# Kernel optimization log

Hardware: AMD Instinct MI355X
Metric: run time of the kernel (lower is better)

The kernel has to match this reference:

```python
import math
import jax, jax.numpy as jnp
from jax import lax
import numpy as np

D_MODEL = 2048
BATCH = 4
SEQ = 4096
DEPTH = 2

CTX_LEN = 256
GRID_W = 64
NORM_EPS = 1e-6

HY_WIDTH = D_MODEL
HY_EMB = 33
HY_BANDS = (HY_EMB - 1) // 2
HY_FILTER_HIDDEN = 64
HY_FAST_DECAY_PCT = 0.3
HY_SLOW_DECAY_PCT = 1.5
HY_DECAY_TARGET = 1e-2

RET_HEADS = 8
RET_QK_DIM = D_MODEL // RET_HEADS
RET_V_DIM = 2 * D_MODEL // RET_HEADS
RET_QK_WIDTH = RET_HEADS * RET_QK_DIM
RET_V_WIDTH = RET_HEADS * RET_V_DIM
RET_CHUNK = 128
ROPE_BASE = 10000.0

SPLIT_SIZES = (RET_QK_WIDTH, RET_QK_WIDTH, RET_V_WIDTH, RET_V_WIDTH, 3 * HY_WIDTH, HY_WIDTH, 2 * D_MODEL)
IN_WIDTH = sum(SPLIT_SIZES)
ADA_WIDTH = 3 * D_MODEL


def rmsnorm(x, g):
    xf = x.astype(jnp.float32)
    y = xf * lax.rsqrt(jnp.mean(xf * xf, axis=-1, keepdims=True) + NORM_EPS)
    return (y * g.astype(jnp.float32)).astype(x.dtype)


def ada_modulation(cond, ada_w, ada_b):
    mod = jax.nn.silu(cond) @ ada_w + ada_b
    return jnp.split(mod, 3, axis=-1)


def short_conv(u, w, b):
    L = u.shape[1]
    up = jnp.pad(u, ((0, 0), (1, 1), (0, 0)))
    return up[:, 0:L] * w[0] + up[:, 1:L + 1] * w[1] + up[:, 2:L + 2] * w[2] + b


def hyena_filters(L, w1, b1, w2, b2, w3, b3, freq, w_out):
    t = jnp.linspace(0.0, 1.0, L, dtype=jnp.float32)[:, None]
    ang = 2.0 * math.pi * jnp.arange(L, dtype=jnp.float32)[:, None] / L
    f = jnp.linspace(1e-4, HY_BANDS - 1, HY_BANDS, dtype=jnp.float32)[None, :]
    z = jnp.concatenate([t, jnp.cos(f * ang), -jnp.sin(f * ang)], axis=-1).astype(w1.dtype)
    h = jnp.sin(freq * (z @ w1 + b1))
    h = jnp.sin(freq * (h @ w2 + b2))
    h = jnp.sin(freq * (h @ w3 + b3))
    h = (h @ w_out).astype(jnp.float32)
    max_decay = math.log(HY_DECAY_TARGET) / HY_FAST_DECAY_PCT
    min_decay = math.log(HY_DECAY_TARGET) / HY_SLOW_DECAY_PCT
    deltas = jnp.abs(jnp.linspace(min_decay, max_decay, HY_WIDTH, dtype=jnp.float32))
    window = jnp.exp(-t * deltas[None, :])
    return h[:, :HY_WIDTH] * window, h[:, HY_WIDTH:] * window


def fft_long_conv(u, hf, hb):
    L, C = hf.shape
    k = jnp.concatenate([hf, jnp.zeros((1, C), jnp.float32), hb[1:][::-1]], axis=0)
    kf = jnp.fft.rfft(k, n=2 * L, axis=0)
    uf = jnp.fft.rfft(u.astype(jnp.float32), n=2 * L, axis=1)
    y = jnp.fft.irfft(uf * kf[None], n=2 * L, axis=1)[:, :L]
    return y.astype(u.dtype)


def to_heads(u, d):
    B, L, _ = u.shape
    return u.reshape(B, L, RET_HEADS, d).transpose(0, 2, 1, 3).astype(jnp.float32)


def rotary_2d(u, row, col):
    dh = u.shape[-1]
    half, quarter = dh // 2, dh // 4
    inv = 1.0 / (ROPE_BASE ** (jnp.arange(quarter, dtype=jnp.float32) / quarter))

    def rot(part, pos):
        a = pos[:, None] * inv[None, :]
        cos, sin = jnp.cos(a), jnp.sin(a)
        p1, p2 = part[..., :quarter], part[..., quarter:]
        return jnp.concatenate([p1 * cos - p2 * sin, p1 * sin + p2 * cos], axis=-1)

    return jnp.concatenate([rot(u[..., :half], row), rot(u[..., half:], col)], axis=-1)


def retention_scan(q, k, v, log_gamma, s0):
    B, H, L, _ = q.shape
    dv = v.shape[-1]
    n = L // RET_CHUNK

    def chunks(u):
        return u.reshape(B, H, n, RET_CHUNK, u.shape[-1]).transpose(2, 0, 1, 3, 4)

    idx = jnp.arange(RET_CHUNK, dtype=jnp.float32)
    lg = log_gamma.astype(jnp.float32)[:, None]
    diff = idx[:, None] - idx[None, :]
    inner_decay = jnp.where(diff >= 0, jnp.exp(lg[:, :, None] * jnp.maximum(diff, 0.0)), 0.0)
    q_decay = jnp.exp(lg * (idx + 1.0))[:, :, None]
    k_decay = jnp.exp(lg * (RET_CHUNK - 1.0 - idx))[:, :, None]
    chunk_decay = jnp.exp(lg * RET_CHUNK)[:, :, None]

    def step(s, blk):
        qi, ki, vi = blk
        scores = jnp.einsum('bhqd,bhkd->bhqk', qi, ki) * inner_decay
        o = jnp.einsum('bhqk,bhkv->bhqv', scores, vi) + jnp.einsum('bhqd,bhdv->bhqv', qi * q_decay, s)
        s = s * chunk_decay + jnp.einsum('bhkd,bhkv->bhdv', ki * k_decay, vi)
        return s, o

    s, o = lax.scan(step, s0, (chunks(q), chunks(k), chunks(v)))
    return o.transpose(1, 2, 0, 3, 4).reshape(B, H, L, dv), s


def head_rmsnorm(o):
    return o * lax.rsqrt(jnp.mean(o * o, axis=-1, keepdims=True) + NORM_EPS)


def mixer(h, rope_pos, s0_f, s0_b, w_in, conv_w, conv_b, f_w1, f_b1, f_w2, f_b2, f_w3, f_b3,
          f_freq, f_wout, hy_bias, log_decay, w_hy_out, w_ret_out, w_o):
    B, L, _ = h.shape
    points = np.cumsum(SPLIT_SIZES)[:-1].tolist()
    q, k, v, ret_gate, hy_in, hy_gate, merge_gate = jnp.split(h @ w_in, points, axis=-1)

    hf, hb = hyena_filters(L, f_w1, f_b1, f_w2, f_b2, f_w3, f_b3, f_freq, f_wout)
    hv, hx0, hx1 = jnp.split(short_conv(hy_in, conv_w, conv_b), 3, axis=-1)
    hv = hv * hx1
    hv = fft_long_conv(hv, hf, hb) + hy_bias * hv
    hy_y = hv * hx0

    q = to_heads(q, RET_QK_DIM)
    k = to_heads(k, RET_QK_DIM) * (RET_QK_DIM ** -0.5)
    v = to_heads(v, RET_V_DIM)
    if rope_pos is not None:
        q = rotary_2d(q, rope_pos[0], rope_pos[1])
        k = rotary_2d(k, rope_pos[0], rope_pos[1])
    o_f, s_f = retention_scan(q, k, v, log_decay[0], s0_f)
    o_b, s_b = retention_scan(jnp.flip(q, 2), jnp.flip(k, 2), jnp.flip(v, 2), log_decay[1], s0_b)
    o = head_rmsnorm(o_f + jnp.flip(o_b, 2))
    ret_y = o.transpose(0, 2, 1, 3).reshape(B, L, RET_V_WIDTH).astype(h.dtype)

    g_hy, g_ret = jnp.split(merge_gate, 2, axis=-1)
    hy_out = (hy_y * jax.nn.silu(hy_gate)) @ w_hy_out
    ret_out = (ret_y * jax.nn.silu(ret_gate)) @ w_ret_out
    out = (jax.nn.sigmoid(g_hy) * hy_out + jax.nn.sigmoid(g_ret) * ret_out) @ w_o
    return out, s_f, s_b


def context_states(h_ctx, w_in, log_decay):
    kv = h_ctx @ w_in[:, RET_QK_WIDTH:2 * RET_QK_WIDTH + RET_V_WIDTH]
    k, v = jnp.split(kv, [RET_QK_WIDTH], axis=-1)
    k = to_heads(k, RET_QK_DIM) * (RET_QK_DIM ** -0.5)
    v = to_heads(v, RET_V_DIM)
    L = k.shape[2]
    pos = jnp.arange(L, dtype=jnp.float32)
    w_f = jnp.exp(log_decay[0][:, None] * (L - 1.0 - pos))
    w_b = jnp.exp(log_decay[1][:, None] * pos)
    s_f = jnp.einsum('bhld,hl,bhlv->bhdv', k, w_f, v)
    s_b = jnp.einsum('bhld,hl,bhlv->bhdv', k, w_b, v)
    return s_f, s_b


def setup_inputs(seed: int = 0) -> dict:
    key = jax.random.key(seed)
    ks = jax.random.split(key, 24)
    f32 = jnp.float32

    def nrm(k, shape, s):
        return jax.random.normal(k, shape, f32) * s

    base_decay = np.log(-np.log(1.0 - 2.0 ** (-5.0 - np.arange(RET_HEADS)))).astype(np.float32)
    return {
        "x": nrm(ks[0], (BATCH, SEQ, D_MODEL), 1.0),
        "c": nrm(ks[1], (BATCH, D_MODEL), 1.0),
        "ctx": nrm(ks[2], (BATCH, CTX_LEN, D_MODEL), 1.0),
        "c_ctx": nrm(ks[3], (D_MODEL,), 1.0),
        "ln_g": 1.0 + nrm(ks[4], (DEPTH, D_MODEL), 0.02),
        "ada_w": nrm(ks[5], (DEPTH, D_MODEL, ADA_WIDTH), 0.5 * D_MODEL ** -0.5),
        "ada_b": nrm(ks[6], (DEPTH, ADA_WIDTH), 0.02),
        "w_in": nrm(ks[7], (DEPTH, D_MODEL, IN_WIDTH), D_MODEL ** -0.5),
        "hy_conv_w": nrm(ks[8], (DEPTH, 3, 3 * HY_WIDTH), 3.0 ** -0.5),
        "hy_conv_b": nrm(ks[9], (DEPTH, 3 * HY_WIDTH), 0.02),
        "hy_filt_w1": nrm(ks[10], (DEPTH, HY_EMB, HY_FILTER_HIDDEN), HY_EMB ** -0.5),
        "hy_filt_b1": nrm(ks[11], (DEPTH, HY_FILTER_HIDDEN), 0.02),
        "hy_filt_w2": nrm(ks[12], (DEPTH, HY_FILTER_HIDDEN, HY_FILTER_HIDDEN), HY_FILTER_HIDDEN ** -0.5),
        "hy_filt_b2": nrm(ks[13], (DEPTH, HY_FILTER_HIDDEN), 0.02),
        "hy_filt_w3": nrm(ks[14], (DEPTH, HY_FILTER_HIDDEN, HY_FILTER_HIDDEN), HY_FILTER_HIDDEN ** -0.5),
        "hy_filt_b3": nrm(ks[15], (DEPTH, HY_FILTER_HIDDEN), 0.02),
        "hy_filt_freq": 1.0 + nrm(ks[16], (DEPTH, HY_FILTER_HIDDEN), 0.02),
        "hy_filt_wout": nrm(ks[17], (DEPTH, HY_FILTER_HIDDEN, 2 * HY_WIDTH), 0.2 * HY_FILTER_HIDDEN ** -0.5),
        "hy_bias": nrm(ks[18], (DEPTH, HY_WIDTH), 0.1),
        "ret_decay": jnp.asarray(base_decay)[None, None, :] + nrm(ks[19], (DEPTH, 2, RET_HEADS), 0.01),
        "w_hy_out": nrm(ks[20], (DEPTH, HY_WIDTH, D_MODEL), HY_WIDTH ** -0.5),
        "w_ret_out": nrm(ks[21], (DEPTH, RET_V_WIDTH, D_MODEL), RET_V_WIDTH ** -0.5),
        "w_o": nrm(ks[22], (DEPTH, D_MODEL, D_MODEL), D_MODEL ** -0.5),
        "final_g": 1.0 + nrm(ks[23], (D_MODEL,), 0.02),
    }


def reference(x, c, ctx, c_ctx, ln_g, ada_w, ada_b, w_in, hy_conv_w, hy_conv_b, hy_filt_w1,
              hy_filt_b1, hy_filt_w2, hy_filt_b2, hy_filt_w3, hy_filt_b3, hy_filt_freq,
              hy_filt_wout, hy_bias, ret_decay, w_hy_out, w_ret_out, w_o, final_g):
    B, L, _ = x.shape
    rows = L // GRID_W
    row = jnp.repeat(jnp.arange(rows, dtype=jnp.float32), GRID_W)
    col = jnp.tile(jnp.arange(GRID_W, dtype=jnp.float32), rows)
    zero_state = jnp.zeros((B, RET_HEADS, RET_QK_DIM, RET_V_DIM), jnp.float32)

    for i in range(DEPTH):
        log_decay = -jnp.exp(ret_decay[i].astype(jnp.float32))
        mixer_params = (w_in[i], hy_conv_w[i], hy_conv_b[i], hy_filt_w1[i], hy_filt_b1[i],
                        hy_filt_w2[i], hy_filt_b2[i], hy_filt_w3[i], hy_filt_b3[i],
                        hy_filt_freq[i], hy_filt_wout[i], hy_bias[i], log_decay,
                        w_hy_out[i], w_ret_out[i], w_o[i])

        sh_c, sc_c, g_c = ada_modulation(c_ctx[None, None, :], ada_w[i], ada_b[i])
        h_ctx = rmsnorm(ctx, ln_g[i]) * (1.0 + sc_c) + sh_c
        if i < DEPTH - 1:
            out_c, s_ctx_f, s_ctx_b = mixer(h_ctx, None, zero_state, zero_state, *mixer_params)
            ctx_next = ctx + g_c * out_c
        else:
            s_ctx_f, s_ctx_b = context_states(h_ctx, w_in[i], log_decay)
            ctx_next = ctx

        sh, sc, g = ada_modulation(c[:, None, :], ada_w[i], ada_b[i])
        h = rmsnorm(x, ln_g[i]) * (1.0 + sc) + sh
        out, _, _ = mixer(h, (row, col), s_ctx_f, s_ctx_b, *mixer_params)
        x = x + g * out
        ctx = ctx_next

    return rmsnorm(x, final_g)
```

## Files before the change

### kernel.hip

```cpp
#include <hip/hip_runtime.h>
#include <hip/hip_cooperative_groups.h>
#include <cstdio>
namespace cg = cooperative_groups;
#ifndef PROBE
#define PROBE 0
#endif

typedef unsigned short bf16_t;
typedef short bf16x8 __attribute__((ext_vector_type(8)));
typedef float f32x4 __attribute__((ext_vector_type(4)));
typedef float f32x16 __attribute__((ext_vector_type(16)));
typedef unsigned u32x4 __attribute__((ext_vector_type(4)));
typedef unsigned u32x2 __attribute__((ext_vector_type(2)));
typedef short s16x4 __attribute__((ext_vector_type(4)));
#define DI __device__ __forceinline__

DI int otid(int wid) { int t; asm volatile("v_mbcnt_lo_u32_b32 %0, -1, 0\n\tv_mbcnt_hi_u32_b32 %0, -1, %0" : "=v"(t)); return wid * 64 + t; }
DI float wsum(float v, int lane) {
#pragma unroll
  for (int o = 32; o > 0; o >>= 1) v += __int_as_float(__builtin_amdgcn_ds_bpermute((lane ^ o) << 2, __float_as_int(v)));
  return v; }
DI float bf2f(bf16_t u) { return __uint_as_float(((unsigned)u) << 16); }
typedef __bf16 bf16v2 __attribute__((ext_vector_type(2)));
typedef float f32v2 __attribute__((ext_vector_type(2)));
// ... 284 lines not shown
};
struct EpiG4 {
  static constexpr bool PERM = false, AFTER_DRAIN = false;
  const float* xin; const float* cin; float* xout; float* cout; const float* mod;
  DI void operator()(const f32x4 (&acc)[2][2][4][2], const pg8::Unit& u, int wr, int wc, int fr, int fq) const {
    const int row0 = u.pm * 256 + wr * 64 + fr, col0 = u.pn * 256 + wc * 32 + 4 * fq;
#pragma unroll
    for (int ai = 0; ai < 2; ++ai)
#pragma unroll
      for (int m = 0; m < 4; ++m) { const int row = row0 + ai * 128 + m * 16;
        const float* src; float* dst; const float* gate;
        if (row < NLAT) { src = xin + (size_t)row * 2048; dst = xout + (size_t)row * 2048; gate = mod + (row >> 12) * 6144 + 4096; }
        else { src = cin + (size_t)(row - NLAT) * 2048; dst = cout + (size_t)(row - NLAT) * 2048; gate = mod + 4 * 6144 + 4096; }
#pragma unroll
        for (int bj = 0; bj < 2; ++bj)
#pragma unroll
          for (int n = 0; n < 2; ++n) { const int col = col0 + bj * 128 + n * 16;
            const f32x4 xv = *(const f32x4*)(src + col), gv = *(const f32x4*)(gate + col);
            *(f32x4*)(dst + col) = xv + gv * acc[ai][bj][m][n]; } }
  }
};

__device__ void phase_mod(const Params& p, unsigned char* shm) {
  float* sc = (float*)shm; float* red = sc + 5 * 2048;
  const int tid = otid(p.wid);
  for (int i = tid; i < 5 * 2048; i += 512) { const int j = i >> 11, k = i & 2047; const float v = (j < 4) ? p.c[j * 2048 + k] : p.c_ctx[k]; sc[i] = v / (1.f + expf(-v)); }
  __syncthreads();
  { const int i = blockIdx.x * 512 + tid; if (i < 4096) { const int pos = i >> 6, j = i & 63; const float inv = 1.f / powf(10000.f, (float)j / 64.f); float sn, cn; sincosf((float)pos * inv, &sn, &cn); ((float2*)(p.ws + OFF_CS))[i] = make_float2(cn, sn); } }
  float* mod = (float*)(p.ws + OFF_MOD);
  const int cq = tid & 7, ks = tid >> 3;
  for (int it = blockIdx.x; it < 384; it += gridDim.x) {
    const int l = it / 192, nb = (it % 192) * 32;
    const float* W = p.ada_w + (size_t)l * 2048 * 6144 + nb + cq * 4;
    float acc[5][4];
#pragma unroll
    for (int j = 0; j < 5; ++j) { acc[j][0] = 0.f; acc[j][1] = 0.f; acc[j][2] = 0.f; acc[j][3] = 0.f; }
#pragma unroll 4
    for (int kk = 0; kk < 32; ++kk) { const int k = ks * 32 + kk; const float4 w = *(const float4*)(W + (size_t)k * 6144);
#pragma unroll
      for (int j = 0; j < 5; ++j) { const float s = sc[j * 2048 + k]; acc[j][0] += s * w.x; acc[j][1] += s * w.y; acc[j][2] += s * w.z; acc[j][3] += s * w.w; } }
#pragma unroll
    for (int j = 0; j < 5; ++j)
#pragma unroll
      for (int e = 0; e < 4; ++e) red[ks * 160 + j * 32 + cq * 4 + e] = acc[j][e];
    __syncthreads();
    if (tid < 160) { float s = 0.f; for (int q = 0; q < 64; ++q) s += red[q * 160 + tid]; const int j = tid >> 5, n = nb + (tid & 31); mod[(l * 5 + j) * 6144 + n] = s + p.ada_b[l * 6144 + n]; }
    __syncthreads();
  }
}

__device__ void cvt_group(int wid, const float* W, bf16_t* Wt, int K, int N, int k0, int n0, float scale, float* tile, bool perm) {
  const int tid = otid(wid);
  float4 v[8];
  int nsrc = n0 + (tid & 15) * 4;
  if (perm) { const int pc = (n0 & 255) + (tid & 15) * 4, r = pc & 127; nsrc = (n0 & ~255) + (pc & 128) + (r >> 3) * 4 + 64 * ((r >> 2) & 1); }
#pragma unroll
  for (int q = 0; q < 4; ++q)
#pragma unroll
    for (int rr = 0; rr < 2; ++rr) { const int k = (tid >> 4) + 32 * rr; v[q * 2 + rr] = *(const float4*)(W + (size_t)(k0 + q * 64 + k) * N + nsrc); }
#pragma unroll
  for (int q = 0; q < 4; ++q)
#pragma unroll
    for (int rr = 0; rr < 2; ++rr) { const int k = (tid >> 4) + 32 * rr, n = (tid & 15) * 4; float* t = tile + q * 4160 + k * 65 + n; const float4 x = v[q * 2 + rr]; t[0] = x.x; t[1] = x.y; t[2] = x.z; t[3] = x.w; }
  __syncthreads();
#pragma unroll
  for (int q = 0; q < 4; ++q) { const int n = tid >> 3, k8 = (tid & 7) * 8; const float* t = tile + q * 4160; u32x4 o;
#pragma unroll
    for (int e = 0; e < 4; ++e) o[e] = pk2(t[(k8 + 2 * e) * 65 + n] * scale, t[(k8 + 2 * e + 1) * 65 + n] * scale);
    *(u32x4*)(Wt + (size_t)(n0 + n) * K + k0 + q * 64 + k8) = o; }
  __syncthreads();
}
__device__ void phase_cvt(const Params& p, int l, unsigned char* shm) {
  float* tile = (float*)shm;
  for (int it = blockIdx.x; it < 4096; it += gridDim.x) {
    if (it < 3072) { const int kg = it & 7, n0 = (it >> 3) * 64;
      cvt_group(p.wid, p.w_in + (size_t)l * DM * INW, (bf16_t*)(p.ws + OFF_WTIN), DM, INW, kg * 256, n0, (n0 >= 2048 && n0 < 4096) ? 0.0625f : 1.f, tile, n0 < 4096); }
    else if (it < 3328) { const int e = it - 3072; cvt_group(p.wid, p.w_hy_out + (size_t)l * DM * DM, (bf16_t*)(p.ws + OFF_WTHY), DM, DM, (e & 7) * 256, (e >> 3) * 64, 1.f, tile, false); }
    else if (it < 3840) { const int e = it - 3328; cvt_group(p.wid, p.w_ret_out + (size_t)l * 4096 * DM, (bf16_t*)(p.ws + OFF_WTRET), 4096, DM, (e & 15) * 256, (e >> 4) * 64, 1.f, tile, false); }
    else { const int e = it - 3840; cvt_group(p.wid, p.w_o + (size_t)l * DM * DM, (bf16_t*)(p.ws + OFF_WTO), DM, DM, (e & 7) * 256, (e >> 3) * 64, 1.f, tile, false); }
  }
}

DI void filt_item(const Params& p, int l, int Ls, int T, bool isctx, unsigned char* shm) {
  float* z = (float*)shm; float* ha = z + 17 * 36; float* hb = ha + 17 * 64;
  const int tid = otid(p.wid);
  const float* w1 = p.fw1 + l * 33 * 64; const float* b1 = p.fb1 + l * 64; const float* w2 = p.fw2 + l * 4096; const float* b2 = p.fb2 + l * 64;
  const float* w3 = p.fw3 + l * 4096; const float* b3 = p.fb3 + l * 64; const float* fq = p.ffreq + l * 64; const float* wout = p.fwout + (size_t)l * 64 * 4096;
  float* w1s = z + 2816; float* w2s = w1s + 2112; float* w3s = w2s + 4096;
  { const float4 a0 = ((const float4*)w2)[tid], a1 = ((const float4*)w2)[tid + 512], b0 = ((const float4*)w3)[tid], b1 = ((const float4*)w3)[tid + 512];
    const float4 c0 = ((const float4*)w1)[tid]; float4 c1 = c0; if (tid < 16) c1 = ((const float4*)w1)[tid + 512];
    ((float4*)w2s)[tid] = a0; ((float4*)w2s)[tid + 512] = a1; ((float4*)w3s)[tid] = b0; ((float4*)w3s)[tid + 512] = b1; ((float4*)w1s)[tid] = c0; if (tid < 16) ((float4*)w1s)[tid + 512] = c1; }
  for (int i = tid; i < 17 * 33; i += 512) { const int pl = i / 33, f = i % 33; int pp = T * 16 + pl; if (pp > Ls - 1) pp = Ls - 1;
    float val;
    if (f == 0) val = (float)pp / (float)(Ls - 1);
    else { const int j = (f - 1) & 15; const float fj = 1e-4f + (float)j * ((15.f - 1e-4f) / 15.f); const float ang = 6.283185307179586f * (float)pp / (float)Ls; const float a = fj * ang; val = (f <= 16) ? cosf(a) : -sinf(a); }
    z[pl * 36 + f] = val; }
  __syncthreads();
  for (int idx = tid; idx < 17 * 16; idx += 512) { const int pl = idx >> 4, j0 = (idx & 15) * 4; float a[4] = {0.f, 0.f, 0.f, 0.f};
#pragma unroll 3
    for (int k = 0; k < 33; ++k) { const float v = z[pl * 36 + k]; const float4 w = *(const float4*)(w1s + k * 64 + j0); a[0] += v * w.x; a[1] += v * w.y; a[2] += v * w.z; a[3] += v * w.w; }
#pragma unroll
    for (int e = 0; e < 4; ++e) ha[pl * 64 + j0 + e] = sinf(fq[j0 + e] * (a[e] + b1[j0 + e])); }
  __syncthreads();
  for (int idx = tid; idx < 17 * 16; idx += 512) { const int pl = idx >> 4, j0 = (idx & 15) * 4; float a[4] = {0.f, 0.f, 0.f, 0.f};
#pragma unroll 4
    for (int k = 0; k < 64; ++k) { const float v = ha[pl * 64 + k]; const float4 w = *(const float4*)(w2s + k * 64 + j0); a[0] += v * w.x; a[1] += v * w.y; a[2] += v * w.z; a[3] += v * w.w; }
#pragma unroll
    for (int e = 0; e < 4; ++e) hb[pl * 64 + j0 + e] = sinf(fq[j0 + e] * (a[e] + b2[j0 + e])); }
  __syncthreads();
  for (int idx = tid; idx < 17 * 16; idx += 512) { const int pl = idx >> 4, j0 = (idx & 15) * 4; float a[4] = {0.f, 0.f, 0.f, 0.f};
#pragma unroll 4
    for (int k = 0; k < 64; ++k) { const float v = hb[pl * 64 + k]; const float4 w = *(const float4*)(w3s + k * 64 + j0); a[0] += v * w.x; a[1] += v * w.y; a[2] += v * w.z; a[3] += v * w.w; }
#pragma unroll
    for (int e = 0; e < 4; ++e) ha[pl * 64 + j0 + e] = sinf(fq[j0 + e] * (a[e] + b3[j0 + e])); }
  __syncthreads();
  const int cb = tid * 4;
  const float mind = logf(0.01f) / 1.5f, maxd = logf(0.01f) / 0.3f;
  bf16_t* G = (bf16_t*)(p.ws + OFF_G + (size_t)l * G_LAYER); float* GC = (float*)(p.ws + OFF_GC);
  float delta[4];
#pragma unroll
  for (int cc = 0; cc < 4; ++cc) delta[cc] = fabsf(mind + (float)(cb + cc) * ((maxd - mind) / 2047.f));
#pragma unroll 1
  for (int pgh = 0; pgh < 4; ++pgh) {
    const int pg = pgh >> 1; const bool isb = (pgh & 1) != 0; const int c4 = cb + (isb ? 2048 : 0);
    const int plb = pg * 8;
    float acc[8][4];
#pragma unroll
    for (int e = 0; e < 8; ++e) { acc[e][0] = 0.f; acc[e][1] = 0.f; acc[e][2] = 0.f; acc[e][3] = 0.f; }
    float4 wA[8], wB[8];
#define FILT_LOAD(buf, kb_) do { _Pragma("unroll") for (int j = 0; j < 8; ++j) buf[j] = *(const float4*)(wout + ((kb_) * 8 + j) * 4096 + c4); } while (0)
#define FILT_FMA(buf, kb_) do { _Pragma("unroll") for (int j = 0; j < 8; ++j) { const float4 wa = buf[j]; const int k = (kb_) * 8 + j; \
      _Pragma("unroll") for (int e = 0; e < 8; ++e) { const float h = ha[(plb + e) * 64 + k]; acc[e][0] += h * wa.x; acc[e][1] += h * wa.y; acc[e][2] += h * wa.z; acc[e][3] += h * wa.w; } } } while (0)
    FILT_LOAD(wA, 0);
#pragma unroll 1
    for (int kb = 0; kb < 8; kb += 2) {
      FILT_LOAD(wB, kb + 1);
      asm volatile("" ::: "memory");
      FILT_FMA(wA, kb);
      asm volatile("" ::: "memory");
      if (kb + 2 < 8) FILT_LOAD(wA, kb + 2);
      asm volatile("" ::: "memory");
      FILT_FMA(wB, kb + 1);
      asm volatile("" ::: "memory");
    }
#undef FILT_LOAD
#undef FILT_FMA
    const int pp0 = T * 16 + plb;
#pragma unroll
    for (int e = 0; e < 8; ++e) { const int pp = pp0 + e; const float tt = (float)pp / (float)(Ls - 1);
      if (pp < Ls && !(isb && pp == 0)) {
        float v[4];
#pragma unroll
        for (int cc = 0; cc < 4; ++cc) v[cc] = acc[e][cc] * __expf(-tt * delta[cc]);
        if (!isctx) { const int m = isb ? LOFF + pp : LOFF - pp; u32x2 o; o[0] = pk2(v[0], v[1]); o[1] = pk2(v[2], v[3]); *(u32x2*)(G + (size_t)m * 2048 + cb) = o; }
        else { const int idx = isb ? 256 - pp : 256 + pp;
#pragma unroll
          for (int cc = 0; cc < 4; ++cc) GC[(size_t)(cb + cc) * 512 + idx] = v[cc]; }
      }
    }
  }
  __syncthreads();
}
__device__ void phase_filters(const Params& p, unsigned char* shm) {
  for (int it = blockIdx.x; it < 528; it += gridDim.x) { const bool ic = it >= 512; filt_item(p, ic ? 0 : (it >> 8), ic ? CTXL : SEQ, ic ? it - 512 : (it & 255), ic, shm); }
}

__device__ void phase_norm(const Params& p, int l) {
  const int lane = otid(p.wid) & 63, gw = blockIdx.x * 8 + (otid(p.wid) >> 6), nw = gridDim.x * 8;
  const float* mod = (const float*)(p.ws + OFF_MOD) + (size_t)l * 5 * 6144; const float* lng = p.ln_g + l * 2048;
  bf16_t* H = (bf16_t*)(p.ws + OFF_H);
  for (int r = gw; r < MT; r += nw) {
    const float* src; int j;
    if (r < NLAT) { src = (l == 0 ? p.x : p.out) + (size_t)r * 2048; j = r >> 12; }
    else { src = (l == 0 ? p.ctx : (const float*)(p.ws + OFF_CTXR)) + (size_t)(r - NLAT) * 2048; j = 4; }
    const float* sh = mod + j * 6144; const float* sc = sh + 2048;
    float4 v[8]; float ss = 0.f;
#pragma unroll
    for (int i = 0; i < 8; ++i) { v[i] = *(const float4*)(src + i * 256 + lane * 4); ss += v[i].x * v[i].x + v[i].y * v[i].y + v[i].z * v[i].z + v[i].w * v[i].w; }
    ss = wsum(ss, lane);
    const float rs = rsqrtf(ss * (1.f / 2048.f) + 1e-6f);
#pragma unroll
    for (int i = 0; i < 8; ++i) { const int col = i * 256 + lane * 4; const float4 g = *(const float4*)(lng + col), a = *(const float4*)(sc + col), b = *(const float4*)(sh + col);
      u32x2 o; o[0] = pk2(v[i].x * rs * g.x * (1.f + a.x) + b.x, v[i].y * rs * g.y * (1.f + a.y) + b.y); o[1] = pk2(v[i].z * rs * g.z * (1.f + a.z) + b.z, v[i].w * rs * g.w * (1.f + a.w) + b.w);
      *(u32x2*)(H + (size_t)r * 2048 + col) = o; }
  }
}
__device__ void phase_final(const Params& p) {
  const int lane = otid(p.wid) & 63, gw = blockIdx.x * 8 + (otid(p.wid) >> 6), nw = gridDim.x * 8;
  for (int r = gw; r < NLAT; r += nw) {
    float* src = p.out + (size_t)r * 2048; float4 v[8]; float ss = 0.f;
#pragma unroll
    for (int i = 0; i < 8; ++i) { v[i] = *(const float4*)(src + i * 256 + lane * 4); ss += v[i].x * v[i].x + v[i].y * v[i].y + v[i].z * v[i].z + v[i].w * v[i].w; }
    ss = wsum(ss, lane);
    const float rs = rsqrtf(ss * (1.f / 2048.f) + 1e-6f);
#pragma unroll
    for (int i = 0; i < 8; ++i) { const int col = i * 256 + lane * 4; const float4 g = *(const float4*)(p.final_g + col); float4 o; o.x = v[i].x * rs * g.x; o.y = v[i].y * rs * g.y; o.z = v[i].z * rs * g.z; o.w = v[i].w * rs * g.w; *(float4*)(src + col) = o; }
  }
}

DI void tok_tile(int tk, int& b, int& t0, bool& isctx) { if (tk < 256) { b = tk >> 6; t0 = (tk & 63) * 64; isctx = false; } else { b = (tk - 256) >> 2; t0 = ((tk - 256) & 3) * 64; isctx = true; } }
DI int tok_row(int b, int t, bool isctx) { return isctx ? NLAT + b * CTXL + t : b * SEQ + t; }

__device__ void phase_prep(const Params& p, int l, unsigned char* shm, int mask) {
  const int tid = otid(p.wid), lane = tid & 63;
  unsigned char* reg2 = shm + 32768;
  (void)lane;
  if (mask & 4) { float* in = (float*)reg2;
    bf16_t* ut = (bf16_t*)(reg2 + 3 * 66 * 64 * 4);
    const bf16_t* PHY = (const bf16_t*)(p.ws + OFF_PHY); bf16_t* HV = (bf16_t*)(p.ws + OFF_HV); bf16_t* HX0 = (bf16_t*)(p.ws + OFF_HX0);
    const float* cw = p.conv_w + (size_t)l * 3 * 6144; const float* cb = p.conv_b + (size_t)l * 6144;
    const int nit = ((l == 0) ? 272 : 256) * 32;
    u32x4 pre[4];
#define PC_DECODE(it_) const int tk = (it_) >> 5, c0 = ((it_) & 31) * 64; int b, t0; bool isctx; tok_tile(tk, b, t0, isctx); const int Ls = isctx ? CTXL : SEQ; const int row0 = tok_row(b, t0, isctx);
#define PC_LOAD(it_) do { PC_DECODE(it_) _Pragma("unroll") for (int e = 0; e < 4; ++e) { const int id = tid + 512 * e; const int pi = id / 528, rem = id % 528, rr = rem >> 3, pc = rem & 7; const int t = t0 - 1 + rr; \
        u32x4 v; v[0] = 0u; v[1] = 0u; v[2] = 0u; v[3] = 0u; if (id < 1584 && t >= 0 && t < Ls) v = *(const u32x4*)(PHY + (size_t)(row0 - 1 + rr) * 6144 + pi * 2048 + c0 + pc * 8); pre[e] = v; } } while (0)
    if ((int)blockIdx.x < nit) PC_LOAD((int)blockIdx.x);
    for (int it = blockIdx.x; it < nit; it += gridDim.x) {
      PC_DECODE(it) (void)Ls;
#pragma unroll
      for (int e = 0; e < 4; ++e) { const int id = tid + 512 * e; if (id < 1584) { const int pi = id / 528, rem = id % 528, rr = rem >> 3, pc = rem & 7; const u32x4 v = pre[e];
        float* d = in + (pi * 66 + rr) * 64 + pc * 8;
        *(float4*)d = make_float4(lo2f(v[0]), hi2f(v[0]), lo2f(v[1]), hi2f(v[1])); *(float4*)(d + 4) = make_float4(lo2f(v[2]), hi2f(v[2]), lo2f(v[3]), hi2f(v[3])); } }
      if (it + (int)gridDim.x < nit) PC_LOAD(it + (int)gridDim.x);
      __syncthreads();
      { const int cg8 = (tid & 7) * 8, tok = tid >> 3;
        float cv[3][8];
#pragma unroll
        for (int pi = 0; pi < 3; ++pi) { const float* wp = cw + pi * 2048 + c0 + cg8;
          const float4 ba = *(const float4*)(cb + pi * 2048 + c0 + cg8), bb = *(const float4*)(cb + pi * 2048 + c0 + cg8 + 4);
          cv[pi][0] = ba.x; cv[pi][1] = ba.y; cv[pi][2] = ba.z; cv[pi][3] = ba.w; cv[pi][4] = bb.x; cv[pi][5] = bb.y; cv[pi][6] = bb.z; cv[pi][7] = bb.w;
#pragma unroll
          for (int k = 0; k < 3; ++k) { const float4 wa = *(const float4*)(wp + k * 6144), wb = *(const float4*)(wp + k * 6144 + 4);
            const float* ip = in + (pi * 66 + tok + k) * 64 + cg8; const float4 xa = *(const float4*)ip, xb = *(const float4*)(ip + 4);
            cv[pi][0] += xa.x * wa.x; cv[pi][1] += xa.y * wa.y; cv[pi][2] += xa.z * wa.z; cv[pi][3] += xa.w * wa.w; cv[pi][4] += xb.x * wb.x; cv[pi][5] += xb.y * wb.y; cv[pi][6] += xb.z * wb.z; cv[pi][7] += xb.w * wb.w; } }
        u32x4 hvp, hxp;
#pragma unroll
        for (int e = 0; e < 4; ++e) { hvp[e] = pk2(cv[0][2 * e] * cv[2][2 * e], cv[0][2 * e + 1] * cv[2][2 * e + 1]); hxp[e] = pk2(cv[1][2 * e], cv[1][2 * e + 1]); }
        *(u32x4*)(HV + (size_t)(row0 + tok) * 2048 + c0 + cg8) = hvp; *(u32x4*)(HX0 + (size_t)(row0 + tok) * 2048 + c0 + cg8) = hxp;
#pragma unroll
        for (int e = 0; e < 4; ++e) { ut[(cg8 + 2 * e) * 66 + tok] = (bf16_t)(hvp[e] & 0xffffu); ut[(cg8 + 2 * e + 1) * 66 + tok] = (bf16_t)(hvp[e] >> 16); } }
      __syncthreads();
      { const int c = tid >> 3, pc = tid & 7; u32x4 o;
#pragma unroll
        for (int e = 0; e < 4; ++e) o[e] = (unsigned)ut[c * 66 + pc * 8 + 2 * e] | ((unsigned)ut[c * 66 + pc * 8 + 2 * e + 1] << 16);
        bf16_t* dst = isctx ? (bf16_t*)(p.ws + OFF_UTC) + ((size_t)(c0 + c) * NB + b) * CTXL + t0 + pc * 8 : (bf16_t*)(p.ws + OFF_UT) + ((size_t)(c0 + c) * NB + b) * SEQ + t0 + pc * 8;
        *(u32x4*)dst = o; }
    }
    __syncthreads();
#undef PC_DECODE
#undef PC_LOAD
  }
}

__device__ void phase_post(const Params& p, int l, unsigned char* shm, int mask) {
  const int tid = otid(p.wid), lane = tid & 63;
  const bf16_t* HV = (const bf16_t*)(p.ws + OFF_HV); const bf16_t* HX0 = (const bf16_t*)(p.ws + OFF_HX0); const bf16_t* PHG = (const bf16_t*)(p.ws + OFF_PHG);
  bf16_t* AH = (bf16_t*)(p.ws + OFF_H); const float* hbias = p.hy_bias + l * 2048;
  if (mask & 1) { float* yt = (float*)shm;
    const bf16_t* UT = (const bf16_t*)(p.ws + OFF_UT);
    const int nit = 256 * 32; u32x4 pre;
#define PA_LOAD(it_) do { const int tk_ = (it_) >> 5, c0_ = ((it_) & 31) * 64, b_ = tk_ >> 6, t0_ = (tk_ & 63) * 64; pre = *(const u32x4*)(UT + ((size_t)(c0_ + (tid >> 3)) * NB + b_) * SEQ + t0_ + (tid & 7) * 8); } while (0)
    if ((int)blockIdx.x < nit) PA_LOAD((int)blockIdx.x);
    for (int it = blockIdx.x; it < nit; it += gridDim.x) {
      const int tk = it >> 5, c0 = (it & 31) * 64, b = tk >> 6, t0 = (tk & 63) * 64, row0 = b * SEQ + t0;
      { const int c = tid >> 3, pc = tid & 7; const u32x4 v = pre; float* d = yt + (pc * 8) * 65 + c;
        d[0] = lo2f(v[0]); d[65] = hi2f(v[0]); d[130] = lo2f(v[1]); d[195] = hi2f(v[1]); d[260] = lo2f(v[2]); d[325] = hi2f(v[2]); d[390] = lo2f(v[3]); d[455] = hi2f(v[3]); }
      if (it + (int)gridDim.x < nit) PA_LOAD(it + (int)gridDim.x);
      __syncthreads();
      { const int cg8 = (tid & 7) * 8, tok = tid >> 3; const size_t o = (size_t)(row0 + tok) * 2048 + c0 + cg8;
        const u32x4 hv = *(const u32x4*)(HV + o), hx = *(const u32x4*)(HX0 + o), hg = *(const u32x4*)(PHG + o);
        const float4 ba = *(const float4*)(hbias + c0 + cg8), bb = *(const float4*)(hbias + c0 + cg8 + 4);
        const float hb[8] = {ba.x, ba.y, ba.z, ba.w, bb.x, bb.y, bb.z, bb.w}; const float* yp = yt + tok * 65 + cg8; u32x4 r;
#pragma unroll
        for (int e = 0; e < 4; ++e) { const float a0 = (yp[2 * e] + hb[2 * e] * lo2f(hv[e])) * lo2f(hx[e]) * siluf_(lo2f(hg[e])), a1 = (yp[2 * e + 1] + hb[2 * e + 1] * hi2f(hv[e])) * hi2f(hx[e]) * siluf_(hi2f(hg[e])); r[e] = pk2(a0, a1); }
        *(u32x4*)(AH + o) = r; }
      __syncthreads();
    }
#undef PA_LOAD
  }
  if (l == 0 && (mask & 2)) { float* gc = (float*)shm; float* us = gc + 32 * 512;
    const bf16_t* UTC = (const bf16_t*)(p.ws + OFF_UTC); const float* GC = (const float*)(p.ws + OFF_GC);
    for (int it = blockIdx.x; it < 16 * 64; it += gridDim.x) {
      const int tk = it >> 6, c0 = (it & 63) * 32, b = tk >> 2, t0 = (tk & 3) * 64, row0 = NLAT + b * CTXL + t0;
#pragma unroll 8
      for (int i = tid; i < 32 * 512; i += 512) gc[i] = GC[(size_t)(c0 + (i >> 9)) * 512 + (i & 511)];
#pragma unroll 8
      for (int i = tid; i < 32 * 256; i += 512) us[i] = bf2f(UTC[((size_t)(c0 + (i >> 8)) * NB + b) * CTXL + (i & 255)]);
      __syncthreads();
      { const int t = tid & 63, cg4 = tid >> 6;
#pragma unroll 1
        for (int e = 0; e < 4; ++e) { const int c = cg4 * 4 + e; const float* g = gc + c * 512 + 256 + t0 + t; const float* u = us + c * 256; float a = 0.f;
#pragma unroll 8
          for (int s = 0; s < 256; ++s) a += u[s] * g[-s];
          const size_t o = (size_t)(row0 + t) * 2048 + c0 + c; const float hv = bf2f(HV[o]);
          AH[o] = f2bf((a + hbias[c0 + c] * hv) * bf2f(HX0[o]) * siluf_(bf2f(PHG[o]))); } }
      __syncthreads();
    }
  }
  if (mask & 4) { bf16_t* OF = (bf16_t*)(p.ws + OFF_OF); const bf16_t* OB = (const bf16_t*)(p.ws + OFF_OB); const bf16_t* RG = (const bf16_t*)(p.ws + OFF_PRG);
    const int gw = blockIdx.x * 8 + (tid >> 6), nw = gridDim.x * 8; const int nrows = (l == 0) ? MT : NLAT;
#pragma unroll 2
    for (int it = gw; it < nrows * 8; it += nw) { const size_t o = (size_t)(it >> 3) * 4096 + (it & 7) * 512 + lane * 8;
      const u32x4 a = *(const u32x4*)(OF + o), bq = *(const u32x4*)(OB + o), g = *(const u32x4*)(RG + o);
      float v[8]; float ss = 0.f;
#pragma unroll
      for (int e = 0; e < 4; ++e) { v[2 * e] = lo2f(a[e]) + lo2f(bq[e]); v[2 * e + 1] = hi2f(a[e]) + hi2f(bq[e]); ss += v[2 * e] * v[2 * e] + v[2 * e + 1] * v[2 * e + 1]; }
      ss = wsum(ss, lane);
      const float rs = rsqrtf(ss * (1.f / 512.f) + 1e-6f);
      u32x4 r;
#pragma unroll
      for (int e = 0; e < 4; ++e) r[e] = pk2(v[2 * e] * rs * siluf_(lo2f(g[e])), v[2 * e + 1] * rs * siluf_(hi2f(g[e])));
      *(u32x4*)(OF + o) = r; }
  }
}

__device__ void phase_conv(const Params& p, int l, unsigned char* shm) {
  const int tid = otid(p.wid), lane = tid & 63, wid = tid >> 6;
  bf16_t* Gs = (bf16_t*)shm;
  bf16_t* Us = (bf16_t*)(shm + 2 * GLEN * 2);
  { unsigned zz = 0u; asm volatile("" : "+v"(zz)); u32x4 z; z[0] = zz; z[1] = zz; z[2] = zz; z[3] = zz; for (int i = tid; i < 2 * 4 * USTR / 8; i += 512) ((u32x4*)Us)[i] = z; }
  __syncthreads();
  const int ch = wid >> 2, q = wid & 3, i = lane & 31, g = lane >> 5, a_l = i >> 2, b = i & 3;
  const bf16_t* G = (const bf16_t*)(p.ws + OFF_G + (size_t)l * G_LAYER); bf16_t* UT = (bf16_t*)(p.ws + OFF_UT);
  const int mb = LOFF - i + 8 * g - 128 * (8 * q + 7);
  const unsigned sh = (unsigned)(mb & 1) * 16u;
  const unsigned* Gd = (const unsigned*)(Gs + ch * GLEN) + (mb >> 1);
  const bf16_t* Ub = Us + (ch * 4 + b) * USTR + 136 * (a_l + 1) + 8 * g;
#define CONV_LDFRAG(dst, n) do { const unsigned* q_ = Gd + 8 * (n); const unsigned d0 = q_[0], d1 = q_[1], d2 = q_[2], d3 = q_[3], d4 = q_[4]; u32x4 r_; \
    r_[0] = __builtin_amdgcn_alignbit(d1, d0, sh); r_[1] = __builtin_amdgcn_alignbit(d2, d1, sh); r_[2] = __builtin_amdgcn_alignbit(d3, d2, sh); r_[3] = __builtin_amdgcn_alignbit(d4, d3, sh); \
    dst = __builtin_bit_cast(bf16x8, r_); } while (0)
  unsigned pgv[17]; u32x4 puv[8];
#define CONV_PREFETCH(pr_) do { \
    _Pragma("unroll") for (int e = 0; e < 17; ++e) { const int m = tid + 512 * e; unsigned v = 0u; if (m >= 33 && m <= 8223) v = *(const unsigned*)(G + (size_t)m * 2048 + 2 * (pr_)); pgv[e] = v; } \
    _Pragma("unroll") for (int e = 0; e < 8; ++e) { const int id = tid + 512 * e, cc = id >> 11, bb = (id >> 9) & 3, s8 = id & 511; puv[e] = *(const u32x4*)(UT + ((size_t)((pr_) * 2 + cc) * 4 + bb) * SEQ + s8 * 8); } } while (0)
  if ((int)blockIdx.x < 1024) CONV_PREFETCH((int)blockIdx.x);
  for (int pr = blockIdx.x; pr < 1024; pr += gridDim.x) {
#pragma unroll
    for (int e = 0; e < 17; ++e) { const int m = tid + 512 * e; if (m < GLEN) { Gs[m] = (bf16_t)(pgv[e] & 0xffffu); Gs[GLEN + m] = (bf16_t)(pgv[e] >> 16); } }
#pragma unroll
    for (int e = 0; e < 8; ++e) { const int id = tid + 512 * e, cc = id >> 11, bb = (id >> 9) & 3, s8 = id & 511; const int sp = 1024 + s8 * 8;
      *(u32x4*)(Us + (cc * 4 + bb) * USTR + sp + 8 * (sp >> 7)) = puv[e]; }
    __syncthreads();
    if (pr + (int)gridDim.x < 1024) CONV_PREFETCH(pr + (int)gridDim.x);
    bf16x8 W[8]; f32x16 acc[4];
#pragma unroll
    for (int h = 0; h < 4; ++h)
#pragma unroll
      for (int e = 0; e < 16; ++e) acc[h][e] = 0.f;
    CONV_LDFRAG(W[2], -6); CONV_LDFRAG(W[3], -5); CONV_LDFRAG(W[4], -4); CONV_LDFRAG(W[5], -3); CONV_LDFRAG(W[6], -2); CONV_LDFRAG(W[7], -1);
#pragma unroll 1
    for (int it = 0; it < 39; ++it) {
#pragma unroll
      for (int u = 0; u < 8; ++u) {
        CONV_LDFRAG(W[u], it * 8 + u);
        const bf16x8 bf = *(const bf16x8*)(Ub + 136 * it + 16 * u);
#pragma unroll
        for (int h = 0; h < 4; ++h) acc[h] = __builtin_amdgcn_mfma_f32_32x32x16_bf16(W[(u - 2 * h) & 7], bf, acc[h], 0, 0, 0);
      }
    }
    { bf16_t* yrow = UT + ((size_t)(pr * 2 + ch) * 4 + b) * SEQ + 128 * (8 * q + a_l) + 4 * g;
#pragma unroll
      for (int h = 0; h < 4; ++h)
#pragma unroll
        for (int rq = 0; rq < 4; ++rq) { u32x2 o; o[0] = pk2(acc[h][4 * rq], acc[h][4 * rq + 1]); o[1] = pk2(acc[h][4 * rq + 2], acc[h][4 * rq + 3]); *(u32x2*)(yrow + 32 * h + 8 * rq) = o; } }
    __syncthreads();
  }
#undef CONV_LDFRAG
#undef CONV_PREFETCH
}

template <int KD> DI f32x16 mma_tile(f32x16 acc, const bf16_t* A, int lda, const bf16_t* B, int ldb, int lane) {
  const int r = lane & 31, g8 = (lane >> 5) * 8; const bf16_t* ap = A + r * lda + g8; const bf16_t* bp = B + r * ldb + g8;
#pragma unroll 4
  for (int k0 = 0; k0 < KD; k0 += 16) acc = __builtin_amdgcn_mfma_f32_32x32x16_bf16(*(const bf16x8*)(ap + k0), *(const bf16x8*)(bp + k0), acc, 0, 0, 0);
  return acc;
}
DI bf16x8 tr_frag(const bf16_t* img, int ld, int lane) {
  const int h = lane >> 5, blk = (lane >> 4) & 1, q = (lane & 15) >> 2, pp = lane & 3;
  const bf16_t* a = img + (8 * h + q) * ld + 16 * blk + 4 * pp;
  const s16x4 r0 = __builtin_amdgcn_ds_read_tr16_b64_v4i16((__attribute__((address_space(3))) s16x4*)a);
  const s16x4 r1 = __builtin_amdgcn_ds_read_tr16_b64_v4i16((__attribute__((address_space(3))) s16x4*)(a + 4 * ld));
  bf16x8 f; f[0] = r0[0]; f[1] = r0[1]; f[2] = r0[2]; f[3] = r0[3]; f[4] = r1[0]; f[5] = r1[1]; f[6] = r1[2]; f[7] = r1[3]; return f;
}
__device__ void phase_ret(const Params& p, int l, unsigned char* shm) {
  constexpr int QS = 264, VS = 144, TS = 72;
  const int tid = otid(p.wid), lane = tid & 63, wid = tid >> 6, g = lane >> 5;
  bf16_t* Qs = (bf16_t*)shm; bf16_t* Ks = Qs + 64 * QS; bf16_t* Vs = Ks + 64 * QS; bf16_t* Ps = Vs + 64 * VS; bf16_t* Sts = Ps + 64 * TS;
  const bf16_t* PQ = (const bf16_t*)(p.ws + OFF_PQ); const bf16_t* PK = (const bf16_t*)(p.ws + OFF_PK); const bf16_t* PV = (const bf16_t*)(p.ws + OFF_PV);
  for (int it0 = blockIdx.x; it0 < 256; it0 += gridDim.x) {
    int it = it0;
    if (gridDim.x == 256) { const int xcd = it0 & 7, idx = it0 >> 3; it = ((xcd + 8 * (idx >> 2)) << 2) | (idx & 3); }
    const int sl = it & 3, dir = (it >> 2) & 1, h = (it >> 3) & 7, b = it >> 6;
    const float lg = -expf(p.ret_decay[(l * 2 + dir) * 8 + h]);
    bf16_t* O = (bf16_t*)(p.ws + (dir ? OFF_OB : OFF_OF));
    for (int i = tid; i < 128 * QS / 2; i += 512) ((unsigned*)Sts)[i] = 0u;
    f32x16 S[4], cross;
#pragma unroll
    for (int x = 0; x < 4; ++x)
#pragma unroll
      for (int e = 0; e < 16; ++e) S[x][e] = 0.f;
#pragma unroll
    for (int e = 0; e < 16; ++e) cross[e] = 0.f;
    const float cd = __expf(lg * 64.f);
    const int tid2 = otid(p.wid), ln2 = tid2 & 63, g2 = ln2 >> 5, w2 = tid2 >> 6;
    float mk[16], dkv[2];
#pragma unroll
    for (int e = 0; e < 2; ++e) { const int tok = (tid2 >> 4) + 32 * e; dkv[e] = __expf(lg * (float)(dir ? tok : 63 - tok)); }
    const int wq = w2 & 3, s_tj = wq >> 1, s_ti = wq & 1;
    const int o_tc = w2 >> 1, o_ti = w2 & 1;
    { const int i = s_ti * 32 + (ln2 & 31);
#pragma unroll
      for (int e = 0; e < 16; ++e) { const int j = s_tj * 32 + (e & 3) + 8 * (e >> 2) + 4 * g2; const int diff = dir ? (j - i) : (i - j); mk[e] = diff >= 0 ? __expf(lg * (float)(dir ? -i : i - 63)) : 0.f; } }
    const int qi = o_ti * 32 + (ln2 & 31);
    const float qd = __expf(lg * (float)(dir ? 64 - qi : qi + 1));
    u32x4 rq[4], rk[4], rv[2];
    const unsigned qo_l = (unsigned)(tid >> 5) * 2048u + (unsigned)(h * 256 + (tid & 31) * 8);
    const unsigned vo_l = (unsigned)(tid >> 4) * 4096u + (unsigned)(h * 512 + sl * 128 + (tid & 15) * 8);
#define RET_CHUNK(step_, isctx_, t0_) do { if ((step_) < 4) { isctx_ = true; t0_ = (dir ? 3 - (step_) : (step_)) * 64; } else { isctx_ = false; const int cn_ = (step_) - 4; t0_ = (dir ? 63 - cn_ : cn_) * 64; } } while (0)
#define RET_LOAD(step_) do { bool ic_; int t0n_; RET_CHUNK(step_, ic_, t0n_); const unsigned rw_ = (unsigned)tok_row(b, t0n_, ic_); \
      _Pragma("unroll") for (int e = 0; e < 4; ++e) { rq[e] = *(const u32x4*)(PQ + (rw_ * 2048u + qo_l + (unsigned)e * 32768u)); rk[e] = *(const u32x4*)(PK + (rw_ * 2048u + qo_l + (unsigned)e * 32768u)); } \
      _Pragma("unroll") for (int e = 0; e < 2; ++e) rv[e] = *(const u32x4*)(PV + (rw_ * 4096u + vo_l + (unsigned)e * 131072u)); } while (0)
    RET_LOAD(0);
#pragma unroll 1
    for (int step = 0; step < 68; ++step) {
      bool isctx; int t0; RET_CHUNK(step, isctx, t0);
      const int row0 = tok_row(b, t0, isctx);
      __syncthreads();
#pragma unroll
      for (int e = 0; e < 4; ++e) { const int row = (tid >> 5) + 16 * e, pc = tid & 31; *(u32x4*)(Qs + row * QS + pc * 8) = rq[e]; *(u32x4*)(Ks + row * QS + pc * 8) = rk[e]; }
#pragma unroll
      for (int e = 0; e < 2; ++e) { u32x4 o;
#pragma unroll
        for (int w = 0; w < 4; ++w) o[w] = pk2(lo2f(rv[e][w]) * dkv[e], hi2f(rv[e][w]) * dkv[e]);
        *(u32x4*)(Vs + ((tid >> 4) + 32 * e) * VS + (tid & 15) * 8) = o; }
      if (step + 1 < 68) RET_LOAD(step + 1);
      __syncthreads();
      if (wid < 4) {
        f32x16 sc;
#pragma unroll
        for (int e = 0; e < 16; ++e) sc[e] = 0.f;
        sc = mma_tile<256>(sc, Ks + s_tj * 32 * QS, QS, Qs + s_ti * 32 * QS, QS, lane);
        const int i = s_ti * 32 + (lane & 31);
#pragma unroll
        for (int r4 = 0; r4 < 4; ++r4) { u32x2 o; o[0] = pk2(sc[4 * r4] * mk[4 * r4], sc[4 * r4 + 1] * mk[4 * r4 + 1]); o[1] = pk2(sc[4 * r4 + 2] * mk[4 * r4 + 2], sc[4 * r4 + 3] * mk[4 * r4 + 3]);
          *(u32x2*)(Ps + i * TS + s_tj * 32 + 8 * r4 + 4 * g) = o; }
      }
#pragma unroll
      for (int e = 0; e < 16; ++e) cross[e] = 0.f;
// ... 152 lines not shown
```

Before: 7.101 ms.

## Fold Hyena bias into filter tap and gate into prep, simplify post

The Hyena skip term bias*v is folded into the filter's zero-lag tap, so the long convolution produces it directly. The silu gate is folded into the x0 multiplier during prep, and the HV buffer write is removed. The post phase then reads only one elementwise tensor instead of three plus the bias. The context direct-convolution path is also rewritten to register-block four outputs per thread with padded shared-memory strides. Together this cuts memory traffic and shared-memory reads, at the cost of rounding the gate product to bf16 earlier and changing where the bias is added, which affects numerics.

Measured after the change: 7.031 ms. About the same (-1.0%).

```diff
diff --git a/kernel.hip b/kernel.hip
--- a/kernel.hip
+++ b/kernel.hip
@@ -460,6 +460,9 @@
         float v[4];
 #pragma unroll
         for (int cc = 0; cc < 4; ++cc) v[cc] = acc[e][cc] * __expf(-tt * delta[cc]);
+        if (!isb && pp == 0) {
+#pragma unroll
+          for (int cc = 0; cc < 4; ++cc) v[cc] += p.hy_bias[l * 2048 + cb + cc]; }
         if (!isctx) { const int m = isb ? LOFF + pp : LOFF - pp; u32x2 o; o[0] = pk2(v[0], v[1]); o[1] = pk2(v[2], v[3]); *(u32x2*)(G + (size_t)m * 2048 + cb) = o; }
         else { const int idx = isb ? 256 - pp : 256 + pp;
 #pragma unroll
@@ -515,7 +518,7 @@
   (void)lane;
   if (mask & 4) { float* in = (float*)reg2;
     bf16_t* ut = (bf16_t*)(reg2 + 3 * 66 * 64 * 4);
-    const bf16_t* PHY = (const bf16_t*)(p.ws + OFF_PHY); bf16_t* HV = (bf16_t*)(p.ws + OFF_HV); bf16_t* HX0 = (bf16_t*)(p.ws + OFF_HX0);
+    const bf16_t* PHY = (const bf16_t*)(p.ws + OFF_PHY); const bf16_t* PHG = (const bf16_t*)(p.ws + OFF_PHG); bf16_t* HX0 = (bf16_t*)(p.ws + OFF_HX0);
     const float* cw = p.conv_w + (size_t)l * 3 * 6144; const float* cb = p.conv_b + (size_t)l * 6144;
     const int nit = ((l == 0) ? 272 : 256) * 32;
     u32x4 pre[4];
@@ -541,10 +544,10 @@
           for (int k = 0; k < 3; ++k) { const float4 wa = *(const float4*)(wp + k * 6144), wb = *(const float4*)(wp + k * 6144 + 4);
             const float* ip = in + (pi * 66 + tok + k) * 64 + cg8; const float4 xa = *(const float4*)ip, xb = *(const float4*)(ip + 4);
             cv[pi][0] += xa.x * wa.x; cv[pi][1] += xa.y * wa.y; cv[pi][2] += xa.z * wa.z; cv[pi][3] += xa.w * wa.w; cv[pi][4] += xb.x * wb.x; cv[pi][5] += xb.y * wb.y; cv[pi][6] += xb.z * wb.z; cv[pi][7] += xb.w * wb.w; } }
-        u32x4 hvp, hxp;
-#pragma unroll
-        for (int e = 0; e < 4; ++e) { hvp[e] = pk2(cv[0][2 * e] * cv[2][2 * e], cv[0][2 * e + 1] * cv[2][2 * e + 1]); hxp[e] = pk2(cv[1][2 * e], cv[1][2 * e + 1]); }
-        *(u32x4*)(HV + (size_t)(row0 + tok) * 2048 + c0 + cg8) = hvp; *(u32x4*)(HX0 + (size_t)(row0 + tok) * 2048 + c0 + cg8) = hxp;
+        u32x4 hvp, hxp; const u32x4 hg = *(const u32x4*)(PHG + (size_t)(row0 + tok) * 2048 + c0 + cg8);
+#pragma unroll
+        for (int e = 0; e < 4; ++e) { hvp[e] = pk2(cv[0][2 * e] * cv[2][2 * e], cv[0][2 * e + 1] * cv[2][2 * e + 1]); hxp[e] = pk2(cv[1][2 * e] * siluf_(lo2f(hg[e])), cv[1][2 * e + 1] * siluf_(hi2f(hg[e]))); }
+        *(u32x4*)(HX0 + (size_t)(row0 + tok) * 2048 + c0 + cg8) = hxp;
 #pragma unroll
         for (int e = 0; e < 4; ++e) { ut[(cg8 + 2 * e) * 66 + tok] = (bf16_t)(hvp[e] & 0xffffu); ut[(cg8 + 2 * e + 1) * 66 + tok] = (bf16_t)(hvp[e] >> 16); } }
       __syncthreads();
@@ -562,8 +565,8 @@
 
 __device__ void phase_post(const Params& p, int l, unsigned char* shm, int mask) {
   const int tid = otid(p.wid), lane = tid & 63;
-  const bf16_t* HV = (const bf16_t*)(p.ws + OFF_HV); const bf16_t* HX0 = (const bf16_t*)(p.ws + OFF_HX0); const bf16_t* PHG = (const bf16_t*)(p.ws + OFF_PHG);
-  bf16_t* AH = (bf16_t*)(p.ws + OFF_H); const float* hbias = p.hy_bias + l * 2048;
+  const bf16_t* HX0 = (const bf16_t*)(p.ws + OFF_HX0);
+  bf16_t* AH = (bf16_t*)(p.ws + OFF_H);
   if (mask & 1) { float* yt = (float*)shm;
     const bf16_t* UT = (const bf16_t*)(p.ws + OFF_UT);
     const int nit = 256 * 32; u32x4 pre;
@@ -576,32 +579,37 @@
       if (it + (int)gridDim.x < nit) PA_LOAD(it + (int)gridDim.x);
       __syncthreads();
       { const int cg8 = (tid & 7) * 8, tok = tid >> 3; const size_t o = (size_t)(row0 + tok) * 2048 + c0 + cg8;
-        const u32x4 hv = *(const u32x4*)(HV + o), hx = *(const u32x4*)(HX0 + o), hg = *(const u32x4*)(PHG + o);
-        const float4 ba = *(const float4*)(hbias + c0 + cg8), bb = *(const float4*)(hbias + c0 + cg8 + 4);
-        const float hb[8] = {ba.x, ba.y, ba.z, ba.w, bb.x, bb.y, bb.z, bb.w}; const float* yp = yt + tok * 65 + cg8; u32x4 r;
-#pragma unroll
-        for (int e = 0; e < 4; ++e) { const float a0 = (yp[2 * e] + hb[2 * e] * lo2f(hv[e])) * lo2f(hx[e]) * siluf_(lo2f(hg[e])), a1 = (yp[2 * e + 1] + hb[2 * e + 1] * hi2f(hv[e])) * hi2f(hx[e]) * siluf_(hi2f(hg[e])); r[e] = pk2(a0, a1); }
+        const u32x4 m1 = *(const u32x4*)(HX0 + o); const float* yp = yt + tok * 65 + cg8; u32x4 r;
+#pragma unroll
+        for (int e = 0; e < 4; ++e) r[e] = pk2(yp[2 * e] * lo2f(m1[e]), yp[2 * e + 1] * hi2f(m1[e]));
         *(u32x4*)(AH + o) = r; }
       __syncthreads();
     }
 #undef PA_LOAD
   }
-  if (l == 0 && (mask & 2)) { float* gc = (float*)shm; float* us = gc + 32 * 512;
+  if (l == 0 && (mask & 2)) { constexpr int GST = 513, UST = 257; float* gc = (float*)shm; float* us = gc + 32 * GST;
     const bf16_t* UTC = (const bf16_t*)(p.ws + OFF_UTC); const float* GC = (const float*)(p.ws + OFF_GC);
     for (int it = blockIdx.x; it < 16 * 64; it += gridDim.x) {
       const int tk = it >> 6, c0 = (it & 63) * 32, b = tk >> 2, t0 = (tk & 3) * 64, row0 = NLAT + b * CTXL + t0;
 #pragma unroll 8
-      for (int i = tid; i < 32 * 512; i += 512) gc[i] = GC[(size_t)(c0 + (i >> 9)) * 512 + (i & 511)];
+      for (int i = tid; i < 32 * 512; i += 512) gc[(i >> 9) * GST + (i & 511)] = GC[(size_t)(c0 + (i >> 9)) * 512 + (i & 511)];
 #pragma unroll 8
-      for (int i = tid; i < 32 * 256; i += 512) us[i] = bf2f(UTC[((size_t)(c0 + (i >> 8)) * NB + b) * CTXL + (i & 255)]);
-      __syncthreads();
-      { const int t = tid & 63, cg4 = tid >> 6;
-#pragma unroll 1
-        for (int e = 0; e < 4; ++e) { const int c = cg4 * 4 + e; const float* g = gc + c * 512 + 256 + t0 + t; const float* u = us + c * 256; float a = 0.f;
-#pragma unroll 8
-          for (int s = 0; s < 256; ++s) a += u[s] * g[-s];
-          const size_t o = (size_t)(row0 + t) * 2048 + c0 + c; const float hv = bf2f(HV[o]);
-          AH[o] = f2bf((a + hbias[c0 + c] * hv) * bf2f(HX0[o]) * siluf_(bf2f(PHG[o]))); } }
+      for (int i = tid; i < 32 * 256; i += 512) us[(i >> 8) * UST + (i & 255)] = bf2f(UTC[((size_t)(c0 + (i >> 8)) * NB + b) * CTXL + (i & 255)]);
+      __syncthreads();
+      { const int c = tid >> 4, t = (tid & 15) * 4; const float* gp = gc + c * GST + 256 + t0 + t; const float* up = us + c * UST;
+        float a0 = 0.f, a1 = 0.f, a2 = 0.f, a3 = 0.f; float w0 = gp[0], w1 = gp[1], w2 = gp[2], w3 = gp[3];
+#pragma unroll 4
+        for (int s = 0; s < 256; s += 4) {
+          const float u0 = up[s], u1 = up[s + 1], u2 = up[s + 2], u3 = up[s + 3];
+          const float n1 = gp[-(s + 1)], n2 = gp[-(s + 2)], n3 = gp[-(s + 3)], n4 = gp[-(s + 4)];
+          a0 += u0 * w0; a1 += u0 * w1; a2 += u0 * w2; a3 += u0 * w3;
+          a0 += u1 * n1; a1 += u1 * w0; a2 += u1 * w1; a3 += u1 * w2;
+          a0 += u2 * n2; a1 += u2 * n1; a2 += u2 * w0; a3 += u2 * w1;
+          a0 += u3 * n3; a1 += u3 * n2; a2 += u3 * n1; a3 += u3 * w0;
+          w3 = n1; w2 = n2; w1 = n3; w0 = n4; }
+        const float av[4] = {a0, a1, a2, a3};
+#pragma unroll
+        for (int j = 0; j < 4; ++j) { const size_t o = (size_t)(row0 + t + j) * 2048 + c0 + c; AH[o] = f2bf(av[j] * bf2f(HX0[o])); } }
       __syncthreads();
     }
   }
```
